# Kernel tuning notes

Hardware: AMD Instinct MI355X
Metric: run time of the kernel (lower is better)

## Reference

```python
import math
import jax, jax.numpy as jnp
from jax import lax


D_MODEL = 1024
BATCH = 8
SEQ = 8192
DEPTH = 2

GRID_W = 64
CTX_LEN = 256
N_BRANCH = 4
BR_WIDTH = 256
MLA_HEADS = 4
MLA_NOPE = 64
MLA_ROPE = 32
MLA_V = 64
MLA_Q_LORA = 256
MLA_KV_LORA = 128
GMLP_GROUPS = 4
GMLP_CHUNK = 128
DIFF_HEADS = 4
DIFF_D = 32
DN_HEADS = 4
DN_DK = 64
DN_DV = 64
DN_CONV = 3
DN_CHUNK = 64

Q_BLOCK = 128
ROPE_BASE = 10000.0
LN_EPS = 1e-6
DEEPNORM_ALPHA = (2 * DEPTH) ** 0.25
DEEPNORM_BETA = (8 * DEPTH) ** -0.25

MLA_COLS = MLA_Q_LORA + MLA_KV_LORA + MLA_ROPE
GMLP_COLS = 2 * BR_WIDTH
DIFF_COLS = 3 * DIFF_HEADS * 2 * DIFF_D
DN_COLS = 3 * BR_WIDTH + 4 * DN_HEADS
GATE_COLS = N_BRANCH * BR_WIDTH
IN_COLS = MLA_COLS + GMLP_COLS + DIFF_COLS + DN_COLS + GATE_COLS
IN_SPLITS = [MLA_COLS, MLA_COLS + GMLP_COLS, MLA_COLS + GMLP_COLS + DIFF_COLS,
             MLA_COLS + GMLP_COLS + DIFF_COLS + DN_COLS]


def layer_norm(x):
    xf = x.astype(jnp.float32)
    mu = jnp.mean(xf, -1, keepdims=True)
    var = jnp.mean(jnp.square(xf - mu), -1, keepdims=True)
    return ((xf - mu) * lax.rsqrt(var + LN_EPS)).astype(x.dtype)


def rms_norm(x, g):
    xf = x.astype(jnp.float32)
    return (xf * lax.rsqrt(jnp.mean(xf * xf, -1, keepdims=True) + LN_EPS)).astype(x.dtype) * g


def l2_normalize(x):
    xf = x.astype(jnp.float32)
    return (xf * lax.rsqrt(jnp.sum(xf * xf, -1, keepdims=True) + LN_EPS)).astype(x.dtype)


def axial_angles(n, rot_dim):
    rows = n // GRID_W
    row = jnp.repeat(jnp.arange(rows, dtype=jnp.float32), GRID_W)
    col = jnp.tile(jnp.arange(GRID_W, dtype=jnp.float32), rows)
    axis_dim = rot_dim // 2
    inv_freq = ROPE_BASE ** (-jnp.arange(0, axis_dim, 2, dtype=jnp.float32) / axis_dim)
    return row[:, None] * inv_freq, col[:, None] * inv_freq


def rope_1d(x, ang):
    cos = jnp.cos(ang)[None, :, None, :].astype(x.dtype)
    sin = jnp.sin(ang)[None, :, None, :].astype(x.dtype)
    x1, x2 = jnp.split(x, 2, axis=-1)
    return jnp.concatenate([x1 * cos - x2 * sin, x2 * cos + x1 * sin], -1)


def rope_2d(x, angles):
    ang_row, ang_col = angles
    xr, xc = jnp.split(x, 2, axis=-1)
    return jnp.concatenate([rope_1d(xr, ang_row), rope_1d(xc, ang_col)], -1)


def sweep_query_blocks(fn, *qs):
    b, t = qs[0].shape[:2]
    nb = t // Q_BLOCK
    blocks = tuple(jnp.swapaxes(q.reshape(b, nb, Q_BLOCK, *q.shape[2:]), 0, 1) for q in qs)
    out = lax.map(lambda blk: fn(*blk), blocks)
    return jnp.swapaxes(out, 0, 1).reshape(b, t, *out.shape[3:])


def softmax_probs(q, k, scale):
    s = jnp.einsum('bqhd,bkhd->bhqk', q, k).astype(jnp.float32) * scale
    return jax.nn.softmax(s, axis=-1)


def mla_project(p, q_norm, w_uq, kv_norm, w_ukv, angles):
    b, t = p.shape[:2]
    cq, ckv, kr = jnp.split(p, [MLA_Q_LORA, MLA_Q_LORA + MLA_KV_LORA], -1)
    q = (rms_norm(cq, q_norm) @ w_uq).reshape(b, t, MLA_HEADS, MLA_NOPE + MLA_ROPE)
    q_nope, q_rope = jnp.split(q, [MLA_NOPE], -1)
    kv = (rms_norm(ckv, kv_norm) @ w_ukv).reshape(b, t, MLA_HEADS, MLA_NOPE + MLA_V)
    k_nope, v = jnp.split(kv, [MLA_NOPE], -1)
    kr = kr[:, :, None, :]
    if angles is not None:
        q_rope = rope_2d(q_rope, angles)
        kr = rope_2d(kr, angles)
    q = jnp.concatenate([q_nope, q_rope], -1)
    k = jnp.concatenate([k_nope, jnp.broadcast_to(kr, (b, t, MLA_HEADS, MLA_ROPE))], -1)
    return q, k, v


def mla_branch(px, pc, angles, q_norm, w_uq, kv_norm, w_ukv, need_ctx):
    b, t = px.shape[:2]
    qx, kx, vx = mla_project(px, q_norm, w_uq, kv_norm, w_ukv, angles)
    qc, kc, vc = mla_project(pc, q_norm, w_uq, kv_norm, w_ukv, None)
    scale = (MLA_NOPE + MLA_ROPE) ** -0.5

    def attend(k, v):
        def block(qb):
            p = softmax_probs(qb, k, scale).astype(v.dtype)
            return jnp.einsum('bhqk,bkhd->bqhd', p, v)
        return block

    k_all = jnp.concatenate([kx, kc], 1)
    v_all = jnp.concatenate([vx, vc], 1)
    yx = sweep_query_blocks(attend(k_all, v_all), qx).reshape(b, t, BR_WIDTH)
    yc = sweep_query_blocks(attend(kc, vc), qc).reshape(b, pc.shape[1], BR_WIDTH) if need_ctx else None
    return yx, yc


def gmlp_branch(p, ln_g, w_s, b_s):
    b, t = p.shape[:2]
    z = jax.nn.gelu(p)
    u, v = jnp.split(z, 2, -1)
    v = layer_norm(v) * ln_g
    v = v.reshape(b, t // GMLP_CHUNK, GMLP_CHUNK, GMLP_GROUPS, BR_WIDTH // GMLP_GROUPS)
    v = jnp.einsum('gpq,bnqgc->bnpgc', w_s, v) + b_s.T[:, :, None]
    return u * v.reshape(b, t, BR_WIDTH)


def diff_project(p, angles):
    b, t = p.shape[:2]
    q, k, v = jnp.split(p, [2 * DIFF_HEADS * DIFF_D, 4 * DIFF_HEADS * DIFF_D], -1)
    q = q.reshape(b, t, DIFF_HEADS, 2, DIFF_D)
    k = k.reshape(b, t, DIFF_HEADS, 2, DIFF_D)
    q1, q2, k1, k2 = q[..., 0, :], q[..., 1, :], k[..., 0, :], k[..., 1, :]
    if angles is not None:
        q1, q2, k1, k2 = (rope_2d(a, angles) for a in (q1, q2, k1, k2))
    return q1, q2, k1, k2, v.reshape(b, t, DIFF_HEADS, 2 * DIFF_D)


def diff_branch(px, pc, angles, lq1, lk1, lq2, lk2, norm_g, lam_init, need_ctx):
    b, t = px.shape[:2]
    lam = (jnp.exp(jnp.sum((lq1 * lk1).astype(jnp.float32)))
           - jnp.exp(jnp.sum((lq2 * lk2).astype(jnp.float32))) + lam_init)
    scale = DIFF_D ** -0.5
    q1x, q2x, k1x, k2x, vx = diff_project(px, angles)
    q1c, q2c, k1c, k2c, vc = diff_project(pc, None)

    def attend(k1, k2, v):
        def block(q1b, q2b):
            p = softmax_probs(q1b, k1, scale) - lam * softmax_probs(q2b, k2, scale)
            return jnp.einsum('bhqk,bkhd->bqhd', p.astype(v.dtype), v)
        return block

    def finish(o):
        return (rms_norm(o, norm_g) * (1.0 - lam_init)).reshape(o.shape[0], o.shape[1], BR_WIDTH)

    k1_all = jnp.concatenate([k1x, k1c], 1)
    k2_all = jnp.concatenate([k2x, k2c], 1)
    v_all = jnp.concatenate([vx, vc], 1)
    yx = finish(sweep_query_blocks(attend(k1_all, k2_all, v_all), q1x, q2x))
    yc = finish(sweep_query_blocks(attend(k1c, k2c, vc), q1c, q2c)) if need_ctx else None
    return yx, yc


def short_conv(x, w):
    t = x.shape[1]
    pad = DN_CONV // 2
    xp = jnp.pad(x, ((0, 0), (pad, pad), (0, 0)))
    y = xp[:, 0:t] * w[0]
    for i in range(1, DN_CONV):
        y = y + xp[:, i:i + t] * w[i]
    return y


def dn_prep(p, conv_w, a_log, dt_bias):
    b, t = p.shape[:2]
    qkv, a, bb = jnp.split(p, [3 * BR_WIDTH, 3 * BR_WIDTH + 2 * DN_HEADS], -1)
    qkv = jax.nn.silu(short_conv(qkv, conv_w))
    q, k, v = jnp.split(qkv, 3, -1)
    q = l2_normalize(q.reshape(b, t, DN_HEADS, DN_DK)) * (DN_DK ** -0.5)
    k = l2_normalize(k.reshape(b, t, DN_HEADS, DN_DK))
    v = v.reshape(b, t, DN_HEADS, DN_DV)
    a = a.reshape(b, t, 2, DN_HEADS).astype(jnp.float32)
    bb = bb.reshape(b, t, 2, DN_HEADS).astype(jnp.float32)
    g = -jnp.exp(a_log.astype(jnp.float32)) * jax.nn.softplus(a + dt_bias.astype(jnp.float32))
    beta = jax.nn.sigmoid(bb)
    return q, k, v, g, beta


def gated_delta_chunked(q, k, v, g, beta, s0):
    b, t, h, _ = q.shape
    dv = v.shape[-1]
    n = t // DN_CHUNK

    def chunked(a):
        a = a.astype(jnp.float32).reshape(b, n, DN_CHUNK, h, *a.shape[3:])
        return jnp.moveaxis(a, (1, 3), (0, 2))

    qc, kc, vc, gc, bc = chunked(q), chunked(k), chunked(v), chunked(g), chunked(beta)
    gam = jnp.cumsum(gc, -1)
    idx = jnp.arange(DN_CHUNK)
    incl = idx[:, None] >= idx[None, :]
    strict = idx[:, None] > idx[None, :]
    decay = jnp.exp(jnp.where(incl, gam[..., :, None] - gam[..., None, :], -jnp.inf))
    kb = kc * bc[..., None]
    a_mat = jnp.where(strict, jnp.einsum('nbhid,nbhjd->nbhij', kb, kc) * decay, 0.0)
    m = a_mat + jnp.eye(DN_CHUNK, dtype=jnp.float32)
    u = lax.linalg.triangular_solve(m, vc * bc[..., None], left_side=True, lower=True, unit_diagonal=True)
    w = lax.linalg.triangular_solve(m, kb * jnp.exp(gam)[..., None], left_side=True, lower=True,
                                    unit_diagonal=True)
    qk = jnp.where(incl, jnp.einsum('nbhid,nbhjd->nbhij', qc, kc) * decay, 0.0)
    q_dec = qc * jnp.exp(gam)[..., None]
    k_dec = kc * jnp.exp(gam[..., -1:] - gam)[..., None]
    last = jnp.exp(gam[..., -1])

    def step(s, xs):
        u_i, w_i, qk_i, qd_i, kd_i, last_i = xs
        v_new = u_i - jnp.einsum('bhcd,bhde->bhce', w_i, s)
        o_i = jnp.einsum('bhcd,bhde->bhce', qd_i, s) + jnp.einsum('bhij,bhje->bhie', qk_i, v_new)
        s = s * last_i[..., None, None] + jnp.einsum('bhcd,bhce->bhde', kd_i, v_new)
        return s, o_i

    s, o = lax.scan(step, s0.astype(jnp.float32), (u, w, qk, q_dec, k_dec, last))
    o = jnp.moveaxis(o, (0, 2), (1, 3)).reshape(b, t, h, dv)
    return o, s


def run_direction(q, k, v, g, beta, s0, d):
    if d == 0:
        return gated_delta_chunked(q, k, v, g[:, :, 0], beta[:, :, 0], s0)
    fl = lambda a: jnp.flip(a, 1)
    o, s = gated_delta_chunked(fl(q), fl(k), fl(v), fl(g[:, :, 1]), fl(beta[:, :, 1]), s0)
    return fl(o), s


def deltanet_branch(px, pc, conv_w, a_log, dt_bias, norm_g, need_ctx):
    b, t = px.shape[:2]
    qx, kx, vx, gx, bx = dn_prep(px, conv_w, a_log, dt_bias)
    qc, kc, vc, gcx, bcx = dn_prep(pc, conv_w, a_log, dt_bias)
    s0 = jnp.zeros((b, DN_HEADS, DN_DK, DN_DV), jnp.float32)
    oc_f, sc_f = run_direction(qc, kc, vc, gcx, bcx, s0, 0)
    oc_b, sc_b = run_direction(qc, kc, vc, gcx, bcx, s0, 1)
    ox_f, _ = run_direction(qx, kx, vx, gx, bx, sc_f, 0)
    ox_b, _ = run_direction(qx, kx, vx, gx, bx, sc_b, 1)

    def finish(o):
        return rms_norm(o.astype(px.dtype), norm_g).reshape(o.shape[0], o.shape[1], BR_WIDTH)

# ... rest of the reference not shown
```

## Files before the change

kernel.hip:

```cpp
#include <hip/hip_runtime.h>
#include <hip/hip_cooperative_groups.h>
#include <cstdio>
#include <cstdint>
namespace cg = cooperative_groups;
#ifndef EXP_ATTN2
#define EXP_ATTN2 0
#endif
#ifndef EXP_SCAN2
#define EXP_SCAN2 0
#endif
#ifndef EXP_DNL2
#define EXP_DNL2 0
#endif
#ifndef EXP_SYNC
#define EXP_SYNC 0
#endif
#ifndef EXP_WIN2
#define EXP_WIN2 0
#endif
#ifndef EXP_ROWS2
#define EXP_ROWS2 0
#endif
#ifndef EXP_GATE2
#define EXP_GATE2 0
// ... 358 lines not shown
        for (int j = 0; j < 9; ++j) acc[j] = 0.f;
        const GAS float* wm = P.in[I_WMOD] + (size_t)l * DM * 3072;
        for (int k = kq * 128; k < kq * 128 + 128; ++k) {
            const float w = wm[(size_t)k * 3072 + n];
#pragma unroll
            for (int j = 0; j < 9; ++j) { const float cv = j < 8 ? P.in[I_C][j * DM + k] : P.in[I_CCTX][k]; acc[j] += siluf(cv) * w; }
        }
        __syncthreads();
#pragma unroll
        for (int j = 0; j < 9; ++j) sc[(kq * 9 + j) * 64 + (tid & 63)] = acc[j];
        __syncthreads();
        for (int o = tid; o < 9 * 64; o += NTH) { const int j = o / 64, nn = o % 64; float s = 0.f;
#pragma unroll
            for (int q8 = 0; q8 < 8; ++q8) s += sc[(q8 * 9 + j) * 64 + nn];
            const int ng = (u % 48) * 64 + nn;
            ((GAS float*)(P.ws + WS_MOD))[((size_t)l * 9 + j) * 3072 + ng] = s + P.in[I_BMOD][l * 3072 + ng]; }
        __syncthreads();
    }
}

__device__ __forceinline__ void phase_h(const LAS Params& P, int l, int hf) {
    const int lane = otid() & 63, gw = obid() * 8 + (otid() >> 6), gs = ogrid() * 8;
    GAS bf16_t* H = (GAS bf16_t*)(P.ws + WS_H);
    for (int r = gw; r < RH; r += gs) {
        const RowInfo ri = row_info(hf, r);
        const GAS float* xr = row_src(P, l, ri);
        const GAS float* md = (const GAS float*)(P.ws + WS_MOD) + ((size_t)l * 9 + (ri.isctx ? 8 : ri.b)) * 3072;
        f32x4 v[4]; float s = 0.f;
#pragma unroll
        for (int i = 0; i < 4; ++i) { v[i] = *(const GAS f32x4*)(xr + 256 * i + 4 * lane); s += (v[i][0] + v[i][1]) + (v[i][2] + v[i][3]); }
        const float mu = wsum(s, lane) * (1.0f / 1024.0f); float q = 0.f;
#pragma unroll
        for (int i = 0; i < 4; ++i) { const f32x4 d = v[i] - mu; q += (d[0] * d[0] + d[1] * d[1]) + (d[2] * d[2] + d[3] * d[3]); }
        const float rstd = rsqrtf(wsum(q, lane) * (1.0f / 1024.0f) + LN_EPS);
#pragma unroll
        for (int i = 0; i < 4; ++i) { const int cb = 256 * i + 4 * lane;
            const f32x4 sh = *(const GAS f32x4*)(md + cb), scv = *(const GAS f32x4*)(md + 1024 + cb);
            const f32x4 h = (v[i] - mu) * rstd * (scv + 1.0f) + sh;
            u32x2 w; w.x = pk2(h[0], h[1]); w.y = pk2(h[2], h[3]);
            *(GAS u32x2*)(H + (size_t)r * DM + cb) = w; }
    }
}

struct EpiWin {
    static constexpr bool PERM = true, AFTER_DRAIN = false;
    GAS unsigned char* ws;
    __device__ __forceinline__ void operator()(const f32x4 (&acc)[2][2][4][2], const Unit& u, int wr, int wc, int fr, int fq) const {
        { const int t_ = otid(); wr = t_ >> 8; wc = (t_ >> 6) & 3; fr = t_ & 15; fq = (t_ >> 4) & 3; }
        GAS bf16_t* base; int ldc, colt;
        if (u.pn < 2) { base = (GAS bf16_t*)(ws + WS_PA); ldc = 512; colt = u.pn * 256; }
        else if (u.pn < 4) { base = (GAS bf16_t*)(ws + WS_PB); ldc = 512; colt = (u.pn - 2) * 256; }
        else if (u.pn < 7) { base = (GAS bf16_t*)(ws + WS_PC); ldc = 768; colt = (u.pn - 4) * 256; }
        else if (u.pn < 10) { base = (GAS bf16_t*)(ws + WS_PD); ldc = 768; colt = (u.pn - 7) * 256; }
        else { base = (GAS bf16_t*)(ws + WS_PG); ldc = 1024; colt = (u.pn - 10) * 256; }
        const int row0 = u.pm * 256 + wr * 64 + fr, col0 = colt + wc * 32 + 8 * fq;
#pragma unroll
        for (int ai = 0; ai < 2; ++ai)
#pragma unroll
            for (int m = 0; m < 4; ++m) { GAS bf16_t* rowp = base + (size_t)(row0 + ai * 128 + m * 16) * ldc + col0;
#pragma unroll
                for (int bj = 0; bj < 2; ++bj) { const f32x4 v0 = acc[ai][bj][m][0], v1 = acc[ai][bj][m][1]; u32x4 w;
                    w.x = cvt_pk_bf16(v0[0], v0[1]); w.y = cvt_pk_bf16(v0[2], v0[3]); w.z = cvt_pk_bf16(v1[0], v1[1]); w.w = cvt_pk_bf16(v1[2], v1[3]);
                    *(GAS u32x4*)(rowp + bj * 128) = w; } }
// ... 41 lines not shown
struct EpiOut {
    static constexpr bool PERM = true, AFTER_DRAIN = false;
    const GAS float* xsrc; const GAS float* csrc; GAS float* xdst; GAS float* cdst; const GAS float* mod; int hf;
    __device__ __forceinline__ void operator()(const f32x4 (&acc)[2][2][4][2], const Unit& u, int wr, int wc, int fr, int fq) const {
        { const int t_ = otid(); wr = t_ >> 8; wc = (t_ >> 6) & 3; fr = t_ & 15; fq = (t_ >> 4) & 3; }
        const int row0 = u.pm * 256 + wr * 64 + fr, col0 = u.pn * 256 + wc * 32 + 8 * fq;
#pragma unroll
        for (int ai = 0; ai < 2; ++ai)
#pragma unroll
            for (int m = 0; m < 4; ++m) { const int r = row0 + ai * 128 + m * 16; const RowInfo ri = row_info(hf, r);
                const size_t ro = ri.isctx ? ((size_t)ri.b * CL + ri.t) * DM : ((size_t)ri.b * SEQ + ri.t) * DM;
                const GAS float* xs = (ri.isctx ? csrc : xsrc) + ro; GAS float* xd = (ri.isctx ? cdst : xdst) + ro;
                const GAS float* gt = mod + (size_t)(ri.isctx ? 8 : ri.b) * 3072 + 2048;
#pragma unroll
                for (int bj = 0; bj < 2; ++bj)
#pragma unroll
                    for (int n = 0; n < 2; ++n) { const int cc = col0 + bj * 128 + 4 * n;
                        const f32x4 xv = *(const GAS f32x4*)(xs + cc), g = *(const GAS f32x4*)(gt + cc);
                        const f32x4 z = xv * DN_ALPHA + g * acc[ai][bj][m][n];
                        *(GAS f32x4*)(xd + cc) = z; } }
    }
};

__device__ __forceinline__ void phase_prep_rows(const LAS Params& P, int l, int hf, bool do_rope = true) {
    const int lane = otid() & 63, gw = obid() * 8 + (otid() >> 6), gs = ogrid() * 8;
    const GAS bf16_t* PA = (const GAS bf16_t*)(P.ws + WS_PA); GAS bf16_t* PC = (GAS bf16_t*)(P.ws + WS_PC); const GAS bf16_t* PD = (const GAS bf16_t*)(P.ws + WS_PD);
    GAS bf16_t* CQN = (GAS bf16_t*)(P.ws + WS_CQN); GAS bf16_t* CKVN = (GAS bf16_t*)(P.ws + WS_CKVN); GAS bf16_t* KR = (GAS bf16_t*)(P.ws + WS_KR);
    GAS bf16_t* DQ = (GAS bf16_t*)(P.ws + WS_DQ); GAS bf16_t* DK = (GAS bf16_t*)(P.ws + WS_DK); GAS bf16_t* DV = (GAS bf16_t*)(P.ws + WS_DV);
    GAS float* GG = (GAS float*)(P.ws + WS_GB); GAS float* BETA = (GAS float*)(P.ws + WS_GB_BETA);
    const GAS float* RC_ = (const GAS float*)(P.ws + WS_ROPE); const GAS float* RS_ = RC_ + SEQ * 16;
    for (int r = gw; r < RH; r += gs) {
        const RowInfo ri = row_info(hf, r);
        const GAS bf16_t* pa = PA + (size_t)r * 512;
        { const u32x2 w = *(const GAS u32x2*)(pa + 4 * lane); const float a0 = lo2f(w.x), a1 = hi2f(w.x), a2 = lo2f(w.y), a3 = hi2f(w.y);
          const float rs = rsqrtf(wsum(a0 * a0 + a1 * a1 + a2 * a2 + a3 * a3, lane) * (1.0f / 256.0f) + LN_EPS);
          const f32x4 g = *(const GAS f32x4*)(P.in[I_QNORM] + l * 256 + 4 * lane);
          u32x2 o; o.x = pk2(a0 * rs * g[0], a1 * rs * g[1]); o.y = pk2(a2 * rs * g[2], a3 * rs * g[3]);
          *(GAS u32x2*)(CQN + (size_t)r * 256 + 4 * lane) = o; }
        { const unsigned w = *(const GAS unsigned*)(pa + 256 + 2 * lane); const float a0 = lo2f(w), a1 = hi2f(w);
          const float rs = rsqrtf(wsum(a0 * a0 + a1 * a1, lane) * (1.0f / 128.0f) + LN_EPS);
          const float g0 = P.in[I_KVNORM][l * 128 + 2 * lane], g1 = P.in[I_KVNORM][l * 128 + 2 * lane + 1];
          *(GAS unsigned*)(CKVN + (size_t)r * 128 + 2 * lane) = pk2(a0 * rs * g0, a1 * rs * g1); }
        { const int d = lane & 31; float v = bf2f(pa[384 + d]); const float ot = shx(v, lane, 8);
          if (!ri.isctx) { const int ti = (d >> 4) * 8 + (d & 7); const float cs = RC_[ri.t * 16 + ti], sn = RS_[ri.t * 16 + ti];
              v = (d & 8) ? v * cs + ot * sn : v * cs - ot * sn; }
          if (lane < 32) KR[(size_t)r * 32 + d] = f2bf(v); }
        if (!ri.isctx && do_rope) { GAS bf16_t* pk = PC + (size_t)r * 768 + 256 + 4 * lane; const u32x2 w = *(const GAS u32x2*)pk;
            float a[4] = {lo2f(w.x), hi2f(w.x), lo2f(w.y), hi2f(w.y)}; float o[4];
            const int d0 = (4 * lane) & 31;
#pragma unroll
            for (int e = 0; e < 4; ++e) { const float ot = shx(a[e], lane, 2); const int d = d0 + e, ti = (d >> 4) * 8 + (d & 7);
                const float cs = RC_[ri.t * 16 + ti], sn = RS_[ri.t * 16 + ti]; o[e] = (d & 8) ? a[e] * cs + ot * sn : a[e] * cs - ot * sn; }
            u32x2 ow; ow.x = pk2(o[0], o[1]); ow.y = pk2(o[2], o[3]); *(GAS u32x2*)pk = ow; }
        { const int seqlen = ri.isctx ? CL : SEQ; const bool hasp = ri.t > 0, hasn = ri.t < seqlen - 1;
          const GAS bf16_t* pd = PD + (size_t)r * 768; const GAS float* cw = P.in[I_CONVW] + (size_t)l * 3 * 768;
#pragma unroll
          for (int sec = 0; sec < 3; ++sec) { const int cb = sec * 256 + 4 * lane;
              const u32x2 wc = *(const GAS u32x2*)(pd + cb); u32x2 wp = (u32x2){0u, 0u}, wn = (u32x2){0u, 0u};
              if (hasp) wp = *(const GAS u32x2*)(pd - 768 + cb); if (hasn) wn = *(const GAS u32x2*)(pd + 768 + cb);
              const f32x4 w0 = *(const GAS f32x4*)(cw + cb), w1 = *(const GAS f32x4*)(cw + 768 + cb), w2 = *(const GAS f32x4*)(cw + 1536 + cb);
              float y[4];
              y[0] = lo2f(wp.x) * w0[0] + lo2f(wc.x) * w1[0] + lo2f(wn.x) * w2[0]; y[1] = hi2f(wp.x) * w0[1] + hi2f(wc.x) * w1[1] + hi2f(wn.x) * w2[1];
              y[2] = lo2f(wp.y) * w0[2] + lo2f(wc.y) * w1[2] + lo2f(wn.y) * w2[2]; y[3] = hi2f(wp.y) * w0[3] + hi2f(wc.y) * w1[3] + hi2f(wn.y) * w2[3];
#pragma unroll
              for (int e = 0; e < 4; ++e) y[e] = siluf(y[e]);
              if (sec < 2) { const float ss = gsum16(y[0] * y[0] + y[1] * y[1] + y[2] * y[2] + y[3] * y[3], lane); float sc = rsqrtf(ss + LN_EPS); if (sec == 0) sc *= 0.125f;
#pragma unroll
                  for (int e = 0; e < 4; ++e) y[e] *= sc; }
              u32x2 o; o.x = pk2(y[0], y[1]); o.y = pk2(y[2], y[3]);
              GAS bf16_t* dst = sec == 0 ? DQ : (sec == 1 ? DK : DV); *(GAS u32x2*)(dst + (size_t)r * 256 + 4 * lane) = o; }
          if (lane < 8) { const float a = bf2f(pa[416 + lane]), bb = bf2f(pa[424 + lane]);
              const float xs = a + P.in[I_DTB][l * 8 + lane]; const float sp = xs > 20.f ? xs : __logf(1.0f + __expf(xs));
              GG[(size_t)r * 8 + lane] = -__expf(P.in[I_ALOG][l * 8 + lane]) * sp; BETA[(size_t)r * 8 + lane] = sigmf(bb); } }
    }
}

__device__ __forceinline__ void phase_gmlp(const LAS Params& P, int l, int hf, LAS unsigned char* lds, bool need_ctx) {
    const int tid = otid(), lane = tid & 63, wid = tid >> 6;
    const GAS bf16_t* PB = (const GAS bf16_t*)(P.ws + WS_PB); const GAS bf16_t* PG = (const GAS bf16_t*)(P.ws + WS_PG); GAS bf16_t* Y1 = (GAS bf16_t*)(P.ws + WS_Y) + (size_t)1 * RH * 256;
    const GAS bf16_t* WS_ = (const GAS bf16_t*)(P.ws + WS_WS) + (size_t)l * 4 * 128 * 128;
    LAS bf16_t* VT = (LAS bf16_t*)lds; constexpr int VP = 136;
    const int nunits = need_ctx ? RH / 128 : RX / 128;
    for (int u = obid(); u < nunits; u += ogrid()) {
        const int r0 = u * 128;
        for (int i = 0; i < 16; ++i) { const int q = 16 * wid + i; const GAS bf16_t* pr = PB + (size_t)(r0 + q) * 512 + 256 + 4 * lane;
            const u32x2 w = *(const GAS u32x2*)pr; float v[4] = {gelu_tanh(lo2f(w.x)), gelu_tanh(hi2f(w.x)), gelu_tanh(lo2f(w.y)), gelu_tanh(hi2f(w.y))};
            const float mu = wsum((v[0] + v[1]) + (v[2] + v[3]), lane) * (1.0f / 256.0f);
            float qs = 0.f;
#pragma unroll
            for (int e = 0; e < 4; ++e) { v[e] -= mu; qs += v[e] * v[e]; }
            const float rstd = rsqrtf(wsum(qs, lane) * (1.0f / 256.0f) + LN_EPS);
            const f32x4 g = *(const GAS f32x4*)(P.in[I_GLNG] + l * 256 + 4 * lane);
#pragma unroll
            for (int e = 0; e < 4; ++e) VT[(4 * lane + e) * VP + q] = f2bf(v[e] * rstd * g[e]); }
        __syncthreads();
        f32x4 acc[16];
#pragma unroll
        for (int nt = 0; nt < 16; ++nt) acc[nt] = (f32x4){0.f, 0.f, 0.f, 0.f};
#pragma unroll
        for (int gg = 0; gg < 4; ++gg) { bf16x8 af[4];
#pragma unroll
            for (int s = 0; s < 4; ++s) af[s] = *(const GAS bf16x8*)(WS_ + ((size_t)gg * 128 + 16 * wid + (lane & 15)) * 128 + 32 * s + 8 * (lane >> 4));
#pragma unroll
            for (int n4 = 0; n4 < 4; ++n4) { const int nt = gg * 4 + n4;
#pragma unroll
                for (int s = 0; s < 4; ++s) { const bf16x8 bfr = *(const LAS bf16x8*)(VT + (16 * nt + (lane & 15)) * VP + 32 * s + 8 * (lane >> 4));
                    acc[nt] = __builtin_amdgcn_mfma_f32_16x16x32_bf16(af[s], bfr, acc[nt], 0, 0, 0); } } }
#pragma unroll
        for (int nt = 0; nt < 16; ++nt) { const int gg = nt >> 2, c = 16 * nt + (lane & 15);
#pragma unroll
            for (int rg = 0; rg < 4; ++rg) { const int p = 16 * wid + 4 * (lane >> 4) + rg; const size_t row = (size_t)(r0 + p);
                const float o = acc[nt][rg] + P.in[I_GBS][((size_t)l * 4 + gg) * 128 + p];
                const float uu = gelu_tanh(bf2f(PB[row * 512 + c])); const float gate = siluf(bf2f(PG[row * 1024 + 256 + c]));
                Y1[row * 256 + c] = f2bf(uu * o * gate); } }
        __syncthreads();
    }
}

__device__ __forceinline__ int dn_perm(int x) { return (x & 32) + 8 * ((x >> 2) & 3) + 4 * ((x >> 4) & 1) + (x & 3); }
__device__ __forceinline__ void phase_dn_local(const LAS Params& P, int hf, LAS unsigned char* lds) {
    const int tid = otid(), lane = tid & 63, wid = __builtin_amdgcn_readfirstlane(tid >> 6);
    constexpr int BP = 72, AP = 68;
    constexpr int OFF_T = 0, SZ_T = 3 * 64 * BP * 2, OFF_A = 2 * SZ_T, SZ_A = 64 * AP * 4, OFF_X = OFF_A + 2 * SZ_A, OFF_G = OFF_X + 64 * 128 * 4, SZ_G = 3 * 64 * 4;
    static_assert(OFF_G + 2 * SZ_G <= 140 * 1024 - 1024, "dn_local LDS map");
    LAS float* sX = (LAS float*)(lds + OFF_X);
    const GAS bf16_t* DQ = (const GAS bf16_t*)(P.ws + WS_DQ); const GAS bf16_t* DK = (const GAS bf16_t*)(P.ws + WS_DK); const GAS bf16_t* DV = (const GAS bf16_t*)(P.ws + WS_DV);
    const GAS float* GG = (const GAS float*)(P.ws + WS_GB); const GAS float* BETA = (const GAS float*)(P.ws + WS_GB_BETA); GAS float* LAST = (GAS float*)(P.ws + WS_GB_LAST);
    const int ntask = (NCH * 8 - obid() + ogrid() - 1) / ogrid();
#define DNL_S1(task_, bs_) do { const int ch = (task_) >> 3, h = ((task_) >> 1) & 3, d = (task_) & 1, rc0 = ch * 64, u = tid - 128; \
        LAS bf16_t* tb = (LAS bf16_t*)(lds + OFF_T + (bs_) * SZ_T); LAS float* sg = (LAS float*)(lds + OFF_G + (bs_) * SZ_G); \
        _Pragma("unroll") for (int k = 0; k < 4; ++k) { const int c = u + 384 * k, ten = c >> 9, rem = c & 511, i = rem >> 3, c8 = (rem & 7) * 8; \
            const size_t off = (size_t)(rc0 + (d ? 63 - i : i)) * 256 + h * 64 + c8; const GAS bf16_t* src = ten == 0 ? DQ : (ten == 1 ? DK : DV); \
            *(LAS u32x4*)(tb + ten * 64 * BP + i * BP + c8) = *(const GAS u32x4*)(src + off); } \
        if (wid == 2) { const size_t row = (size_t)(rc0 + (d ? 63 - lane : lane)); float g = GG[row * 8 + d * 4 + h]; \
            _Pragma("unroll") for (int o = 1; o < 64; o <<= 1) { const float tt = __int_as_float(__builtin_amdgcn_ds_bpermute(((lane - o) & 63) << 2, __float_as_int(g))); if (lane >= o) g += tt; } \
            sg[lane] = g; sg[64 + lane] = BETA[row * 8 + d * 4 + h]; sg[128 + lane] = __expf(g); \
            if (lane == 63) LAST[(d * NCH + ch) * 4 + h] = __expf(g); } } while (0)
#define DNL_S2(task_, bs_) do { const int ch = (task_) >> 3, h = ((task_) >> 1) & 3, d = (task_) & 1, u = tid - 128; const size_t tile = ((size_t)(d * NCH + ch) * 4 + h) * 4096; \
        GAS bf16_t* QKt = (GAS bf16_t*)(P.ws + WS_DQK) + tile; GAS bf16_t* QDt = (GAS bf16_t*)(P.ws + WS_DQD) + tile; GAS bf16_t* KDTt = (GAS bf16_t*)(P.ws + WS_DKDT) + tile; \
        const LAS bf16_t* sqb = (const LAS bf16_t*)(lds + OFF_T + (bs_) * SZ_T); const LAS bf16_t* skb = sqb + 64 * BP; \
        LAS float* sAT = (LAS float*)(lds + OFF_A + (bs_) * SZ_A); const LAS float* sgam = (const LAS float*)(lds + OFF_G + (bs_) * SZ_G); const LAS float* sbeta = sgam + 64; const LAS float* seg = sgam + 128; \
        for (int job = wid - 2; job < 26; job += 6) { \
            const bool iskk = job < 10; int mt, nt; \
            if (iskk) { const int q = job; mt = q < 1 ? 0 : (q < 3 ? 1 : (q < 6 ? 2 : 3)); nt = q - (mt * (mt + 1)) / 2; } else { const int q = job - 10; mt = q >> 2; nt = q & 3; } \
            f32x4 acc = (f32x4){0.f, 0.f, 0.f, 0.f}; \
            if (mt >= nt) { \
                const LAS bf16_t* ab = (iskk ? skb : sqb) + (16 * mt + (lane & 15)) * BP + 8 * (lane >> 4); const LAS bf16_t* bb = skb + (16 * nt + (lane & 15)) * BP + 8 * (lane >> 4); \
                _Pragma("unroll") for (int s2 = 0; s2 < 2; ++s2) acc = __builtin_amdgcn_mfma_f32_16x16x32_bf16(*(const LAS bf16x8*)(ab + 32 * s2), *(const LAS bf16x8*)(bb + 32 * s2), acc, 0, 0, 0); } \
            const int j = 16 * nt + (lane & 15); const float gj = sgam[j]; \
            _Pragma("unroll") for (int rg = 0; rg < 4; ++rg) { const int i = 16 * mt + 4 * (lane >> 4) + rg; const float dec = j <= i ? __expf(sgam[i] - gj) : 0.f; \
                if (iskk) sAT[j * AP + i] = j < i ? sbeta[i] * acc[rg] * dec : 0.f; \
                else QKt[i * 64 + dn_perm(j)] = f2bf(acc[rg] * dec); } } \
        for (int it = u; it < 512; it += 384) { const int i = it >> 3, j0 = (it & 7) * 8; const int p0 = dn_perm(j0); const float egi = seg[i]; \
          const u32x4 qw = *(const LAS u32x4*)(sqb + i * BP + j0); \
          u32x2 x0, x1; x0.x = pk2(lo2f(qw.x) * egi, hi2f(qw.x) * egi); x0.y = pk2(lo2f(qw.y) * egi, hi2f(qw.y) * egi); x1.x = pk2(lo2f(qw.z) * egi, hi2f(qw.z) * egi); x1.y = pk2(lo2f(qw.w) * egi, hi2f(qw.w) * egi); \
          *(GAS u32x2*)(QDt + i * 64 + p0) = x0; *(GAS u32x2*)(QDt + i * 64 + p0 + 8) = x1; \
          const int dk = i; const float gl = sgam[63]; float kd[8]; \
          _Pragma("unroll") for (int jj = 0; jj < 8; ++jj) kd[jj] = bf2f(skb[(j0 + jj) * BP + dk]) * __expf(gl - sgam[j0 + jj]); \
          u32x2 y0, y1; y0.x = pk2(kd[0], kd[1]); y0.y = pk2(kd[2], kd[3]); y1.x = pk2(kd[4], kd[5]); y1.y = pk2(kd[6], kd[7]); \
          *(GAS u32x2*)(KDTt + dk * 64 + p0) = y0; *(GAS u32x2*)(KDTt + dk * 64 + p0 + 8) = y1; } } while (0)
    if (ntask > 0) { if (wid >= 2) DNL_S1(obid(), 0); __syncthreads(); if (wid >= 2) DNL_S2(obid(), 0); __syncthreads(); }
    for (int n = 0; n < ntask; ++n) {
        const int task = obid() + n * ogrid(), cur = n & 1, nxt = cur ^ 1; const bool has_next = n + 1 < ntask; const int tnext = task + ogrid();
        if (wid < 2) {
            const LAS bf16_t* skb = (const LAS bf16_t*)(lds + OFF_T + cur * SZ_T) + 64 * BP; const LAS bf16_t* svb = skb + 64 * BP;
            const LAS float* sAT = (const LAS float*)(lds + OFF_A + cur * SZ_A); const LAS float* sbeta = (const LAS float*)(lds + OFF_G + cur * SZ_G) + 64; const LAS float* seg = sbeta + 64;
            const int col = tid & 63; const bool isw = tid >= 64;
#pragma unroll 1
            for (int b = 0; b < 4; ++b) {
                if (b == 2) __syncthreads();
                float acc[16];
#pragma unroll
                for (int r = 0; r < 16; ++r) { const int i = 16 * b + r; acc[r] = isw ? bf2f(skb[i * BP + col]) * sbeta[i] * seg[i] : bf2f(svb[i * BP + col]) * sbeta[i]; }
#pragma unroll 4
                for (int j = 0; j < 16 * b; ++j) { const float xj = sX[j * 128 + tid];
#pragma unroll
                    for (int r4 = 0; r4 < 4; ++r4) { const f32x4 av = *(const LAS f32x4*)(sAT + j * AP + 16 * b + 4 * r4);
                        acc[4 * r4] -= av[0] * xj; acc[4 * r4 + 1] -= av[1] * xj; acc[4 * r4 + 2] -= av[2] * xj; acc[4 * r4 + 3] -= av[3] * xj; } }
#pragma unroll
                for (int jj = 0; jj < 16; ++jj) { const float x = acc[jj]; sX[(16 * b + jj) * 128 + tid] = x;
#pragma unroll
                    for (int r4 = jj / 4; r4 < 4; ++r4) { const f32x4 av = *(const LAS f32x4*)(sAT + (16 * b + jj) * AP + 16 * b + 4 * r4);
#pragma unroll
                        for (int e2 = 0; e2 < 4; ++e2) if (4 * r4 + e2 > jj) acc[4 * r4 + e2] -= av[e2] * x; } }
            }
        } else {
            if (has_next) DNL_S1(tnext, nxt);
            __syncthreads();
            if (has_next) DNL_S2(tnext, nxt);
        }
        __syncthreads();
        { const int ch = task >> 3, h = (task >> 1) & 3, d = task & 1; const size_t tile = ((size_t)(d * NCH + ch) * 4 + h) * 4096;
          GAS bf16_t* Wt = (GAS bf16_t*)(P.ws + WS_DW) + tile; GAS bf16_t* UTt = (GAS bf16_t*)(P.ws + WS_DUT) + tile;
          const int i = tid >> 3, c8 = (tid & 7) * 8;
          u32x4 w; w.x = pk2(sX[(c8) * 128 + i], sX[(c8 + 1) * 128 + i]); w.y = pk2(sX[(c8 + 2) * 128 + i], sX[(c8 + 3) * 128 + i]);
          w.z = pk2(sX[(c8 + 4) * 128 + i], sX[(c8 + 5) * 128 + i]); w.w = pk2(sX[(c8 + 6) * 128 + i], sX[(c8 + 7) * 128 + i]);
          *(GAS u32x4*)(UTt + i * 64 + c8) = w;
          const LAS float* xr = sX + i * 128 + 64 + c8; const int p0 = dn_perm(c8);
          u32x2 y0, y1; y0.x = pk2(xr[0], xr[1]); y0.y = pk2(xr[2], xr[3]); y1.x = pk2(xr[4], xr[5]); y1.y = pk2(xr[6], xr[7]);
          *(GAS u32x2*)(Wt + i * 64 + p0) = y0; *(GAS u32x2*)(Wt + i * 64 + p0 + 8) = y1; }
        __syncthreads();
    }
#undef DNL_S1
#undef DNL_S2
}

__device__ __forceinline__ bf16x8 pack_b(const f32x4& a, const f32x4& b) {
// ... 228 lines not shown
            const int v = su[0];
            if (v >= nper) break;
            if (v < 128) { const int g = q + 8 * (v >> 5), kind = g < 16 ? 1 : 0, w = g & 15; attn_unit(P, lds, l, hf, kind, w >> 2, w & 3, v & 31, false); }
            else { const int g = q + 8 * (v - 128), kind = g < 16 ? 1 : 0, w = g & 15; attn_unit(P, lds, l, hf, kind, w >> 2, w & 3, 0, true); }
        } }
}

__device__ __forceinline__ void phase_dn_finish(const LAS Params& P, int l, int nrows) {
    const int lane = otid() & 63, gw = obid() * 8 + (otid() >> 6), gs = ogrid() * 8;
    const GAS bf16_t* OF = (const GAS bf16_t*)(P.ws + WS_OF); const GAS bf16_t* OB = (const GAS bf16_t*)(P.ws + WS_OB); const GAS bf16_t* PG = (const GAS bf16_t*)(P.ws + WS_PG);
    GAS bf16_t* Y3 = (GAS bf16_t*)(P.ws + WS_Y) + (size_t)3 * RH * 256;
    for (int r = gw; r < nrows; r += gs) {
        const u32x2 a = *(const GAS u32x2*)(OF + (size_t)r * 256 + 4 * lane), b = *(const GAS u32x2*)(OB + (size_t)r * 256 + 4 * lane), gw4 = *(const GAS u32x2*)(PG + (size_t)r * 1024 + 768 + 4 * lane);
        float o[4] = {lo2f(a.x) + lo2f(b.x), hi2f(a.x) + hi2f(b.x), lo2f(a.y) + lo2f(b.y), hi2f(a.y) + hi2f(b.y)};
        const float rs = rsqrtf(gsum16(o[0] * o[0] + o[1] * o[1] + o[2] * o[2] + o[3] * o[3], lane) * (1.0f / 64.0f) + LN_EPS);
        const f32x4 ng = *(const GAS f32x4*)(P.in[I_DNNORM] + l * 64 + ((4 * lane) & 63));
        u32x2 w; w.x = pk2(o[0] * rs * ng[0] * siluf(lo2f(gw4.x)), o[1] * rs * ng[1] * siluf(hi2f(gw4.x))); w.y = pk2(o[2] * rs * ng[2] * siluf(lo2f(gw4.y)), o[3] * rs * ng[3] * siluf(hi2f(gw4.y)));
        *(GAS u32x2*)(Y3 + (size_t)r * 256 + 4 * lane) = w;
    }
}

__device__ __forceinline__ void phase_ln_out(const LAS Params& P, int l, int hf, int nrows) {
    const int lane = otid() & 63, gw = obid() * 8 + (otid() >> 6), gs = ogrid() * 8;
    for (int r = gw; r < nrows; r += gs) {
        const RowInfo ri = row_info(hf, r); GAS float* xr = row_dst(P, ri);
        f32x4 v[4]; float s = 0.f;
#pragma unroll
        for (int i = 0; i < 4; ++i) { v[i] = *(const GAS f32x4*)(xr + 256 * i + 4 * lane); s += (v[i][0] + v[i][1]) + (v[i][2] + v[i][3]); }
        const float mu = wsum(s, lane) * (1.0f / 1024.0f); float q = 0.f;
#pragma unroll
        for (int i = 0; i < 4; ++i) { const f32x4 d = v[i] - mu; q += (d[0] * d[0] + d[1] * d[1]) + (d[2] * d[2] + d[3] * d[3]); }
        const float rstd = rsqrtf(wsum(q, lane) * (1.0f / 1024.0f) + LN_EPS);
#pragma unroll
        for (int i = 0; i < 4; ++i) { const int cb = 256 * i + 4 * lane; const f32x4 g = *(const GAS f32x4*)(P.in[I_LNG] + l * DM + cb), bb = *(const GAS f32x4*)(P.in[I_LNB] + l * DM + cb);
            *(GAS f32x4*)(xr + cb) = (v[i] - mu) * rstd * g + bb; }
    }
}

#define XB_TMO      128
#define XB_XCNT(j)  (256  + 64 * (j))
#define XB_XSUB(j)  (1280 + 64 * (j))
#define XB_XGEN(j)  (2304 + 64 * (j))
#define XB_TOP      3328
#define XB_TOPGEN   3392
#define XCD_BAR_WORDS 3456
#define XB_SPIN_CAP (1u << 18)

__device__ __forceinline__ unsigned xb_ld(unsigned* p)              { return __hip_atomic_load(p, __ATOMIC_RELAXED, __HIP_MEMORY_SCOPE_AGENT); }
__device__ __forceinline__ unsigned xb_add(unsigned* p, unsigned v) { return __hip_atomic_fetch_add(p, v, __ATOMIC_RELAXED, __HIP_MEMORY_SCOPE_AGENT); }
__device__ __forceinline__ unsigned xb_xcc_id() { return (unsigned)__builtin_amdgcn_s_getreg((3 << 11) | 20) & 0xFu; }
#define XB_SPIN(cond, bar) do { unsigned _sp = 0; while (cond) { __builtin_amdgcn_s_sleep(1); \
    if ((++_sp & 255u) == 0u) { if (xb_ld(&(bar)[XB_TMO])) break; if (_sp > XB_SPIN_CAP) { atomicAdd(&(bar)[XB_TMO], 1u); break; } } } } while (0)

struct XcdBarrier {
    unsigned* bar; unsigned x;
    volatile LAS unsigned* st;
};

// ... 155 lines not shown
```

Measured before the change: 10.83 ms.

## Software-prefetch next rows in row phases and transpose MFMA epilogues for vector stores

In the LayerNorm input, prep, and output-LN row loops, the next row's data is now loaded into registers before the current row is processed. This hides global load latency behind compute. The gMLP and DeltaNet QK MFMAs swap their operands so each lane holds four consecutive columns, which lets the epilogues write packed 8-byte stores instead of scalar ones. The DeltaNet forward-substitution also preloads its triangular block into registers and unrolls the inner loop further. The cost is higher register pressure, which could lower occupancy, and conv boundary handling is changed to clamped loads with zero-mask multipliers.

```diff
diff --git a/kernel.hip b/kernel.hip
--- a/kernel.hip
+++ b/kernel.hip
@@ -404,13 +404,20 @@
 __device__ __forceinline__ void phase_h(const LAS Params& P, int l, int hf) {
     const int lane = otid() & 63, gw = obid() * 8 + (otid() >> 6), gs = ogrid() * 8;
     GAS bf16_t* H = (GAS bf16_t*)(P.ws + WS_H);
+    if (gw >= RH) return;
+    f32x4 v[4], vn[4];
+    { const RowInfo ri = row_info(hf, gw); const GAS float* xr = row_src(P, l, ri);
+#pragma unroll
+      for (int i = 0; i < 4; ++i) v[i] = *(const GAS f32x4*)(xr + 256 * i + 4 * lane); }
     for (int r = gw; r < RH; r += gs) {
         const RowInfo ri = row_info(hf, r);
-        const GAS float* xr = row_src(P, l, ri);
+        { const int rn = r + gs < RH ? r + gs : r; const RowInfo rin = row_info(hf, rn); const GAS float* xn = row_src(P, l, rin);
+#pragma unroll
+          for (int i = 0; i < 4; ++i) vn[i] = *(const GAS f32x4*)(xn + 256 * i + 4 * lane); }
         const GAS float* md = (const GAS float*)(P.ws + WS_MOD) + ((size_t)l * 9 + (ri.isctx ? 8 : ri.b)) * 3072;
-        f32x4 v[4]; float s = 0.f;
-#pragma unroll
-        for (int i = 0; i < 4; ++i) { v[i] = *(const GAS f32x4*)(xr + 256 * i + 4 * lane); s += (v[i][0] + v[i][1]) + (v[i][2] + v[i][3]); }
+        float s = 0.f;
+#pragma unroll
+        for (int i = 0; i < 4; ++i) s += (v[i][0] + v[i][1]) + (v[i][2] + v[i][3]);
         const float mu = wsum(s, lane) * (1.0f / 1024.0f); float q = 0.f;
 #pragma unroll
         for (int i = 0; i < 4; ++i) { const f32x4 d = v[i] - mu; q += (d[0] * d[0] + d[1] * d[1]) + (d[2] * d[2] + d[3] * d[3]); }
@@ -421,6 +428,8 @@
             const f32x4 h = (v[i] - mu) * rstd * (scv + 1.0f) + sh;
             u32x2 w; w.x = pk2(h[0], h[1]); w.y = pk2(h[2], h[3]);
             *(GAS u32x2*)(H + (size_t)r * DM + cb) = w; }
+#pragma unroll
+        for (int i = 0; i < 4; ++i) v[i] = vn[i];
     }
 }
 
@@ -508,43 +517,55 @@
     }
 };
 
+struct PrepRow { u32x2 cq; unsigned ckv; unsigned short kr, a, bb; u32x2 pk; u32x2 pd[3][3]; };
+__device__ __forceinline__ void prep_load(const LAS Params& P, int hf, int r, int lane, PrepRow& w) {
+    const GAS bf16_t* pa = (const GAS bf16_t*)(P.ws + WS_PA) + (size_t)r * 512; const RowInfo ri = row_info(hf, r);
+    w.cq = *(const GAS u32x2*)(pa + 4 * lane); w.ckv = *(const GAS unsigned*)(pa + 256 + 2 * lane); w.kr = pa[384 + (lane & 31)]; w.a = pa[416 + (lane & 7)]; w.bb = pa[424 + (lane & 7)];
+    w.pk = *(const GAS u32x2*)((const GAS bf16_t*)(P.ws + WS_PC) + (size_t)r * 768 + 256 + 4 * lane);
+    const int seqlen = ri.isctx ? CL : SEQ; const int rp = ri.t > 0 ? r - 1 : r, rn = ri.t < seqlen - 1 ? r + 1 : r;
+    const GAS bf16_t* PD = (const GAS bf16_t*)(P.ws + WS_PD);
+#pragma unroll
+    for (int sec = 0; sec < 3; ++sec) { const int cb = sec * 256 + 4 * lane;
+        w.pd[sec][0] = *(const GAS u32x2*)(PD + (size_t)rp * 768 + cb); w.pd[sec][1] = *(const GAS u32x2*)(PD + (size_t)r * 768 + cb); w.pd[sec][2] = *(const GAS u32x2*)(PD + (size_t)rn * 768 + cb); }
+}
 __device__ __forceinline__ void phase_prep_rows(const LAS Params& P, int l, int hf, bool do_rope = true) {
     const int lane = otid() & 63, gw = obid() * 8 + (otid() >> 6), gs = ogrid() * 8;
-    const GAS bf16_t* PA = (const GAS bf16_t*)(P.ws + WS_PA); GAS bf16_t* PC = (GAS bf16_t*)(P.ws + WS_PC); const GAS bf16_t* PD = (const GAS bf16_t*)(P.ws + WS_PD);
+    GAS bf16_t* PC = (GAS bf16_t*)(P.ws + WS_PC);
     GAS bf16_t* CQN = (GAS bf16_t*)(P.ws + WS_CQN); GAS bf16_t* CKVN = (GAS bf16_t*)(P.ws + WS_CKVN); GAS bf16_t* KR = (GAS bf16_t*)(P.ws + WS_KR);
     GAS bf16_t* DQ = (GAS bf16_t*)(P.ws + WS_DQ); GAS bf16_t* DK = (GAS bf16_t*)(P.ws + WS_DK); GAS bf16_t* DV = (GAS bf16_t*)(P.ws + WS_DV);
     GAS float* GG = (GAS float*)(P.ws + WS_GB); GAS float* BETA = (GAS float*)(P.ws + WS_GB_BETA);
     const GAS float* RC_ = (const GAS float*)(P.ws + WS_ROPE); const GAS float* RS_ = RC_ + SEQ * 16;
+    if (gw >= RH) return;
+    PrepRow cur, nxt; prep_load(P, hf, gw, lane, cur);
     for (int r = gw; r < RH; r += gs) {
         const RowInfo ri = row_info(hf, r);
-        const GAS bf16_t* pa = PA + (size_t)r * 512;
-        { const u32x2 w = *(const GAS u32x2*)(pa + 4 * lane); const float a0 = lo2f(w.x), a1 = hi2f(w.x), a2 = lo2f(w.y), a3 = hi2f(w.y);
+        prep_load(P, hf, r + gs < RH ? r + gs : r, lane, nxt);
+        { const u32x2 w = cur.cq; const float a0 = lo2f(w.x), a1 = hi2f(w.x), a2 = lo2f(w.y), a3 = hi2f(w.y);
           const float rs = rsqrtf(wsum(a0 * a0 + a1 * a1 + a2 * a2 + a3 * a3, lane) * (1.0f / 256.0f) + LN_EPS);
           const f32x4 g = *(const GAS f32x4*)(P.in[I_QNORM] + l * 256 + 4 * lane);
           u32x2 o; o.x = pk2(a0 * rs * g[0], a1 * rs * g[1]); o.y = pk2(a2 * rs * g[2], a3 * rs * g[3]);
           *(GAS u32x2*)(CQN + (size_t)r * 256 + 4 * lane) = o; }
-        { const unsigned w = *(const GAS unsigned*)(pa + 256 + 2 * lane); const float a0 = lo2f(w), a1 = hi2f(w);
+        { const unsigned w = cur.ckv; const float a0 = lo2f(w), a1 = hi2f(w);
           const float rs = rsqrtf(wsum(a0 * a0 + a1 * a1, lane) * (1.0f / 128.0f) + LN_EPS);
           const float g0 = P.in[I_KVNORM][l * 128 + 2 * lane], g1 = P.in[I_KVNORM][l * 128 + 2 * lane + 1];
           *(GAS unsigned*)(CKVN + (size_t)r * 128 + 2 * lane) = pk2(a0 * rs * g0, a1 * rs * g1); }
-        { const int d = lane & 31; float v = bf2f(pa[384 + d]); const float ot = shx(v, lane, 8);
+        { const int d = lane & 31; float v = bf2f(cur.kr); const float ot = shx(v, lane, 8);
           if (!ri.isctx) { const int ti = (d >> 4) * 8 + (d & 7); const float cs = RC_[ri.t * 16 + ti], sn = RS_[ri.t * 16 + ti];
               v = (d & 8) ? v * cs + ot * sn : v * cs - ot * sn; }
           if (lane < 32) KR[(size_t)r * 32 + d] = f2bf(v); }
-        if (!ri.isctx && do_rope) { GAS bf16_t* pk = PC + (size_t)r * 768 + 256 + 4 * lane; const u32x2 w = *(const GAS u32x2*)pk;
+        if (!ri.isctx && do_rope) { GAS bf16_t* pk = PC + (size_t)r * 768 + 256 + 4 * lane; const u32x2 w = cur.pk;
             float a[4] = {lo2f(w.x), hi2f(w.x), lo2f(w.y), hi2f(w.y)}; float o[4];
             const int d0 = (4 * lane) & 31;
 #pragma unroll
             for (int e = 0; e < 4; ++e) { const float ot = shx(a[e], lane, 2); const int d = d0 + e, ti = (d >> 4) * 8 + (d & 7);
                 const float cs = RC_[ri.t * 16 + ti], sn = RS_[ri.t * 16 + ti]; o[e] = (d & 8) ? a[e] * cs + ot * sn : a[e] * cs - ot * sn; }
             u32x2 ow; ow.x = pk2(o[0], o[1]); ow.y = pk2(o[2], o[3]); *(GAS u32x2*)pk = ow; }
-        { const int seqlen = ri.isctx ? CL : SEQ; const bool hasp = ri.t > 0, hasn = ri.t < seqlen - 1;
-          const GAS bf16_t* pd = PD + (size_t)r * 768; const GAS float* cw = P.in[I_CONVW] + (size_t)l * 3 * 768;
+        { const int seqlen = ri.isctx ? CL : SEQ; const float mp = ri.t > 0 ? 1.f : 0.f, mn = ri.t < seqlen - 1 ? 1.f : 0.f;
+          const GAS float* cw = P.in[I_CONVW] + (size_t)l * 3 * 768;
 #pragma unroll
           for (int sec = 0; sec < 3; ++sec) { const int cb = sec * 256 + 4 * lane;
-              const u32x2 wc = *(const GAS u32x2*)(pd + cb); u32x2 wp = (u32x2){0u, 0u}, wn = (u32x2){0u, 0u};
-              if (hasp) wp = *(const GAS u32x2*)(pd - 768 + cb); if (hasn) wn = *(const GAS u32x2*)(pd + 768 + cb);
-              const f32x4 w0 = *(const GAS f32x4*)(cw + cb), w1 = *(const GAS f32x4*)(cw + 768 + cb), w2 = *(const GAS f32x4*)(cw + 1536 + cb);
+              const u32x2 wp = cur.pd[sec][0], wc = cur.pd[sec][1], wn = cur.pd[sec][2];
+              const f32x4 w0 = *(const GAS f32x4*)(cw + cb) * mp, w1 = *(const GAS f32x4*)(cw + 768 + cb), w2 = *(const GAS f32x4*)(cw + 1536 + cb) * mn;
               float y[4];
               y[0] = lo2f(wp.x) * w0[0] + lo2f(wc.x) * w1[0] + lo2f(wn.x) * w2[0]; y[1] = hi2f(wp.x) * w0[1] + hi2f(wc.x) * w1[1] + hi2f(wn.x) * w2[1];
               y[2] = lo2f(wp.y) * w0[2] + lo2f(wc.y) * w1[2] + lo2f(wn.y) * w2[2]; y[3] = hi2f(wp.y) * w0[3] + hi2f(wc.y) * w1[3] + hi2f(wn.y) * w2[3];
@@ -555,9 +576,10 @@
                   for (int e = 0; e < 4; ++e) y[e] *= sc; }
               u32x2 o; o.x = pk2(y[0], y[1]); o.y = pk2(y[2], y[3]);
               GAS bf16_t* dst = sec == 0 ? DQ : (sec == 1 ? DK : DV); *(GAS u32x2*)(dst + (size_t)r * 256 + 4 * lane) = o; }
-          if (lane < 8) { const float a = bf2f(pa[416 + lane]), bb = bf2f(pa[424 + lane]);
+          if (lane < 8) { const float a = bf2f(cur.a), bb = bf2f(cur.bb);
               const float xs = a + P.in[I_DTB][l * 8 + lane]; const float sp = xs > 20.f ? xs : __logf(1.0f + __expf(xs));
               GG[(size_t)r * 8 + lane] = -__expf(P.in[I_ALOG][l * 8 + lane]) * sp; BETA[(size_t)r * 8 + lane] = sigmf(bb); } }
+        cur = nxt;
     }
 }
 
@@ -569,8 +591,12 @@
     const int nunits = need_ctx ? RH / 128 : RX / 128;
     for (int u = obid(); u < nunits; u += ogrid()) {
         const int r0 = u * 128;
-        for (int i = 0; i < 16; ++i) { const int q = 16 * wid + i; const GAS bf16_t* pr = PB + (size_t)(r0 + q) * 512 + 256 + 4 * lane;
-            const u32x2 w = *(const GAS u32x2*)pr; float v[4] = {gelu_tanh(lo2f(w.x)), gelu_tanh(hi2f(w.x)), gelu_tanh(lo2f(w.y)), gelu_tanh(hi2f(w.y))};
+        u32x2 wrow[16];
+#pragma unroll
+        for (int i = 0; i < 16; ++i) wrow[i] = *(const GAS u32x2*)(PB + (size_t)(r0 + 16 * wid + i) * 512 + 256 + 4 * lane);
+#pragma unroll
+        for (int i = 0; i < 16; ++i) { const int q = 16 * wid + i;
+            const u32x2 w = wrow[i]; float v[4] = {gelu_tanh(lo2f(w.x)), gelu_tanh(hi2f(w.x)), gelu_tanh(lo2f(w.y)), gelu_tanh(hi2f(w.y))};
             const float mu = wsum((v[0] + v[1]) + (v[2] + v[3]), lane) * (1.0f / 256.0f);
             float qs = 0.f;
 #pragma unroll
@@ -591,14 +617,14 @@
             for (int n4 = 0; n4 < 4; ++n4) { const int nt = gg * 4 + n4;
 #pragma unroll
                 for (int s = 0; s < 4; ++s) { const bf16x8 bfr = *(const LAS bf16x8*)(VT + (16 * nt + (lane & 15)) * VP + 32 * s + 8 * (lane >> 4));
-                    acc[nt] = __builtin_amdgcn_mfma_f32_16x16x32_bf16(af[s], bfr, acc[nt], 0, 0, 0); } } }
-#pragma unroll
-        for (int nt = 0; nt < 16; ++nt) { const int gg = nt >> 2, c = 16 * nt + (lane & 15);
-#pragma unroll
-            for (int rg = 0; rg < 4; ++rg) { const int p = 16 * wid + 4 * (lane >> 4) + rg; const size_t row = (size_t)(r0 + p);
-                const float o = acc[nt][rg] + P.in[I_GBS][((size_t)l * 4 + gg) * 128 + p];
-                const float uu = gelu_tanh(bf2f(PB[row * 512 + c])); const float gate = siluf(bf2f(PG[row * 1024 + 256 + c]));
-                Y1[row * 256 + c] = f2bf(uu * o * gate); } }
+                    acc[nt] = __builtin_amdgcn_mfma_f32_16x16x32_bf16(bfr, af[s], acc[nt], 0, 0, 0); } } }
+#pragma unroll
+        for (int nt = 0; nt < 16; ++nt) { const int gg = nt >> 2, c0 = 16 * nt + 4 * (lane >> 4), p = 16 * wid + (lane & 15); const size_t row = (size_t)(r0 + p);
+            const float bs = P.in[I_GBS][((size_t)l * 4 + gg) * 128 + p];
+            const u32x2 uw = *(const GAS u32x2*)(PB + row * 512 + c0), gw2 = *(const GAS u32x2*)(PG + row * 1024 + 256 + c0);
+            const float o0 = gelu_tanh(lo2f(uw.x)) * (acc[nt][0] + bs) * siluf(lo2f(gw2.x)), o1 = gelu_tanh(hi2f(uw.x)) * (acc[nt][1] + bs) * siluf(hi2f(gw2.x));
+            const float o2 = gelu_tanh(lo2f(uw.y)) * (acc[nt][2] + bs) * siluf(lo2f(gw2.y)), o3 = gelu_tanh(hi2f(uw.y)) * (acc[nt][3] + bs) * siluf(hi2f(gw2.y));
+            u32x2 ow; ow.x = pk2(o0, o1); ow.y = pk2(o2, o3); *(GAS u32x2*)(Y1 + row * 256 + c0) = ow; }
         __syncthreads();
     }
 }
@@ -632,11 +658,14 @@
             f32x4 acc = (f32x4){0.f, 0.f, 0.f, 0.f}; \
             if (mt >= nt) { \
                 const LAS bf16_t* ab = (iskk ? skb : sqb) + (16 * mt + (lane & 15)) * BP + 8 * (lane >> 4); const LAS bf16_t* bb = skb + (16 * nt + (lane & 15)) * BP + 8 * (lane >> 4); \
-                _Pragma("unroll") for (int s2 = 0; s2 < 2; ++s2) acc = __builtin_amdgcn_mfma_f32_16x16x32_bf16(*(const LAS bf16x8*)(ab + 32 * s2), *(const LAS bf16x8*)(bb + 32 * s2), acc, 0, 0, 0); } \
-            const int j = 16 * nt + (lane & 15); const float gj = sgam[j]; \
-            _Pragma("unroll") for (int rg = 0; rg < 4; ++rg) { const int i = 16 * mt + 4 * (lane >> 4) + rg; const float dec = j <= i ? __expf(sgam[i] - gj) : 0.f; \
-                if (iskk) sAT[j * AP + i] = j < i ? sbeta[i] * acc[rg] * dec : 0.f; \
-                else QKt[i * 64 + dn_perm(j)] = f2bf(acc[rg] * dec); } } \
+                _Pragma("unroll") for (int s2 = 0; s2 < 2; ++s2) { const bf16x8 fa = *(const LAS bf16x8*)(ab + 32 * s2), fb = *(const LAS bf16x8*)(bb + 32 * s2); \
+                    acc = iskk ? __builtin_amdgcn_mfma_f32_16x16x32_bf16(fa, fb, acc, 0, 0, 0) : __builtin_amdgcn_mfma_f32_16x16x32_bf16(fb, fa, acc, 0, 0, 0); } } \
+            if (iskk) { const int j = 16 * nt + (lane & 15); const float gj = sgam[j]; \
+                _Pragma("unroll") for (int rg = 0; rg < 4; ++rg) { const int i = 16 * mt + 4 * (lane >> 4) + rg; const float dec = j < i ? __expf(sgam[i] - gj) : 0.f; \
+                    sAT[j * AP + i] = sbeta[i] * acc[rg] * dec; } } \
+            else { const int i = 16 * mt + (lane & 15), jb = 16 * nt + 4 * (lane >> 4); const float gi = sgam[i]; float qv[4];        \
+                _Pragma("unroll") for (int rg = 0; rg < 4; ++rg) { const int j = jb + rg; qv[rg] = j <= i ? acc[rg] * __expf(gi - sgam[j]) : 0.f; } \
+                u32x2 w2; w2.x = pk2(qv[0], qv[1]); w2.y = pk2(qv[2], qv[3]); *(GAS u32x2*)(QKt + i * 64 + dn_perm(jb)) = w2; } } \
         for (int it = u; it < 512; it += 384) { const int i = it >> 3, j0 = (it & 7) * 8; const int p0 = dn_perm(j0); const float egi = seg[i]; \
           const u32x4 qw = *(const LAS u32x4*)(sqb + i * BP + j0); \
           u32x2 x0, x1; x0.x = pk2(lo2f(qw.x) * egi, hi2f(qw.x) * egi); x0.y = pk2(lo2f(qw.y) * egi, hi2f(qw.y) * egi); x1.x = pk2(lo2f(qw.z) * egi, hi2f(qw.z) * egi); x1.y = pk2(lo2f(qw.w) * egi, hi2f(qw.w) * egi); \
@@ -658,17 +687,22 @@
                 float acc[16];
 #pragma unroll
                 for (int r = 0; r < 16; ++r) { const int i = 16 * b + r; acc[r] = isw ? bf2f(skb[i * BP + col]) * sbeta[i] * seg[i] : bf2f(svb[i * BP + col]) * sbeta[i]; }
-#pragma unroll 4
+#pragma unroll 8
                 for (int j = 0; j < 16 * b; ++j) { const float xj = sX[j * 128 + tid];
 #pragma unroll
                     for (int r4 = 0; r4 < 4; ++r4) { const f32x4 av = *(const LAS f32x4*)(sAT + j * AP + 16 * b + 4 * r4);
                         acc[4 * r4] -= av[0] * xj; acc[4 * r4 + 1] -= av[1] * xj; acc[4 * r4 + 2] -= av[2] * xj; acc[4 * r4 + 3] -= av[3] * xj; } }
+                f32x4 tv[16][4];
+#pragma unroll
+                for (int jj = 0; jj < 16; ++jj)
+#pragma unroll
+                    for (int r4 = jj / 4; r4 < 4; ++r4) tv[jj][r4] = *(const LAS f32x4*)(sAT + (16 * b + jj) * AP + 16 * b + 4 * r4);
 #pragma unroll
                 for (int jj = 0; jj < 16; ++jj) { const float x = acc[jj]; sX[(16 * b + jj) * 128 + tid] = x;
 #pragma unroll
-                    for (int r4 = jj / 4; r4 < 4; ++r4) { const f32x4 av = *(const LAS f32x4*)(sAT + (16 * b + jj) * AP + 16 * b + 4 * r4);
-#pragma unroll
-                        for (int e2 = 0; e2 < 4; ++e2) if (4 * r4 + e2 > jj) acc[4 * r4 + e2] -= av[e2] * x; } }
+                    for (int r4 = jj / 4; r4 < 4; ++r4) {
+#pragma unroll
+                        for (int e2 = 0; e2 < 4; ++e2) if (4 * r4 + e2 > jj) acc[4 * r4 + e2] -= tv[jj][r4][e2] * x; } }
             }
         } else {
             if (has_next) DNL_S1(tnext, nxt);
@@ -943,11 +977,19 @@
 
 __device__ __forceinline__ void phase_ln_out(const LAS Params& P, int l, int hf, int nrows) {
     const int lane = otid() & 63, gw = obid() * 8 + (otid() >> 6), gs = ogrid() * 8;
+    if (gw >= nrows) return;
+    f32x4 v[4], vn[4];
+    { const RowInfo ri = row_info(hf, gw); const GAS float* xr = row_dst(P, ri);
+#pragma unroll
+      for (int i = 0; i < 4; ++i) v[i] = *(const GAS f32x4*)(xr + 256 * i + 4 * lane); }
     for (int r = gw; r < nrows; r += gs) {
         const RowInfo ri = row_info(hf, r); GAS float* xr = row_dst(P, ri);
-        f32x4 v[4]; float s = 0.f;
-#pragma unroll
-        for (int i = 0; i < 4; ++i) { v[i] = *(const GAS f32x4*)(xr + 256 * i + 4 * lane); s += (v[i][0] + v[i][1]) + (v[i][2] + v[i][3]); }
+        { const int rn = r + gs < nrows ? r + gs : r; const RowInfo rin = row_info(hf, rn); const GAS float* xn = row_dst(P, rin);
+#pragma unroll
+          for (int i = 0; i < 4; ++i) vn[i] = *(const GAS f32x4*)(xn + 256 * i + 4 * lane); }
+        float s = 0.f;
+#pragma unroll
+        for (int i = 0; i < 4; ++i) s += (v[i][0] + v[i][1]) + (v[i][2] + v[i][3]);
         const float mu = wsum(s, lane) * (1.0f / 1024.0f); float q = 0.f;
 #pragma unroll
         for (int i = 0; i < 4; ++i) { const f32x4 d = v[i] - mu; q += (d[0] * d[0] + d[1] * d[1]) + (d[2] * d[2] + d[3] * d[3]); }
@@ -955,6 +997,8 @@
 #pragma unroll
         for (int i = 0; i < 4; ++i) { const int cb = 256 * i + 4 * lane; const f32x4 g = *(const GAS f32x4*)(P.in[I_LNG] + l * DM + cb), bb = *(const GAS f32x4*)(P.in[I_LNB] + l * DM + cb);
             *(GAS f32x4*)(xr + cb) = (v[i] - mu) * rstd * g + bb; }
+#pragma unroll
+        for (int i = 0; i < 4; ++i) v[i] = vn[i];
     }
 }
 
```

Measured after the change: 10.45 ms. 3.5% less time.
